# Kernel optimization log

Hardware: AMD Instinct MI355X
Metric: run time of the kernel (lower is better)

The kernel has to match this reference:

```python
import jax, jax.numpy as jnp
from jax import lax
import numpy as np

D_MODEL = 1024
BATCH = 16
SEQ = 256
DEPTH = 4
DEC_BATCH = 2
DEC_SEQ = 1024

GRID_W = 64
D_BRANCH = 512
D_POOL = D_BRANCH
POOL_WINDOWS = (2, 4, 8, 16)
N_POOL_GROUPS = 4
POOL_GROUP = D_POOL // N_POOL_GROUPS
D_SGU = D_BRANCH
N_SGU_GROUPS = 4
SGU_GROUP = D_SGU // N_SGU_GROUPS
CHUNK = 128
D_MLSTM = D_BRANCH
N_MLSTM_HEADS = 4
HEAD_DIM = D_MLSTM // N_MLSTM_HEADS
MLSTM_CHUNK = 64
N_BRANCH = 3
D_FF = 4 * D_MODEL
EPS = 1e-6
IN_WIDTHS = (D_POOL, D_SGU, D_SGU, D_MLSTM, D_MLSTM, D_MLSTM, D_MLSTM, 4 * N_MLSTM_HEADS)
D_IN = D_POOL + 2 * D_SGU + 4 * D_MLSTM + 4 * N_MLSTM_HEADS + N_BRANCH * D_MODEL


def rmsnorm(x, g):
    x32 = x.astype(jnp.float32)
    y = x32 * lax.rsqrt(jnp.mean(x32 * x32, axis=-1, keepdims=True) + EPS)
    return (y * g.astype(jnp.float32)).astype(x.dtype)


def centred_mean(x, w, axis):
    n = x.shape[axis]
    s = jnp.cumsum(x.astype(jnp.float32), axis=axis)
    pad = [(0, 0)] * x.ndim
    pad[axis] = (1, 0)
    s = jnp.pad(s, pad)
    t = jnp.arange(n)
    lo = jnp.clip(t - w // 2, 0, n)
    hi = jnp.clip(t + (w - w // 2), 0, n)
    total = jnp.take(s, hi, axis=axis) - jnp.take(s, lo, axis=axis)
    shape = [1] * x.ndim
    shape[axis] = n
    cnt = (hi - lo).astype(jnp.float32).reshape(shape)
    return total / cnt


def pool_branch(xp, w_pool, pool_scale, grid):
    B, T, _ = xp.shape
    groups = jnp.split(xp, N_POOL_GROUPS, axis=-1)
    outs = []
    for g, win in zip(groups, POOL_WINDOWS):
        if grid:
            rows = T // GRID_W
            gg = g.reshape(B, rows, GRID_W, POOL_GROUP)
            pooled = centred_mean(centred_mean(gg, win, 2), win, 1).reshape(B, T, POOL_GROUP)
        else:
            pooled = centred_mean(g, win, 1)
        outs.append(pooled - g.astype(jnp.float32))
    d = jnp.stack(outs, axis=2).astype(xp.dtype)
    y = jnp.einsum('btgc,gcd->btgd', d, w_pool).reshape(B, T, D_POOL)
    return y * pool_scale


def sgu_branch(u, v, g_sgu, w_sgu, b_sgu):
    B, T, _ = u.shape
    vn = rmsnorm(v, g_sgu).reshape(B, T // CHUNK, CHUNK, N_SGU_GROUPS, SGU_GROUP)
    mixed = jnp.einsum('gpq,bnqgc->bnpgc', w_sgu, vn) + jnp.swapaxes(b_sgu, 0, 1)[None, None, :, :, None]
    return u * mixed.reshape(B, T, D_SGU)


def mlstm_scan(q, k, v, i_pre, logf, C0, n0, m0):
    B, T, H, Dh = q.shape
    L = MLSTM_CHUNK
    nc = T // L

    def to_chunks(a):
        return jnp.moveaxis(a.reshape(B, nc, L, *a.shape[2:]), 1, 0)

    xs = (to_chunks(q), to_chunks(k), to_chunks(v), to_chunks(i_pre), to_chunks(logf))
    causal = jnp.tril(jnp.ones((L, L), dtype=bool))

    def step(carry, xc):
        C, n, m = carry
        qc, kc, vc, ic, fc = xc
        b = jnp.cumsum(fc, axis=1)
        dmat = b[:, :, None, :] - b[:, None, :, :] + ic[:, None, :, :]
        dmat = jnp.where(causal[None, :, :, None], dmat, -jnp.inf)
        inter = b + m[:, None, :]
        m_t = jnp.maximum(inter, jnp.max(dmat, axis=2))
        w_intra = jnp.exp(dmat - m_t[:, :, None, :])
        w_inter = jnp.exp(inter - m_t)
        s = jnp.einsum('bthd,bshd->btsh', qc, kc) * w_intra
        num = jnp.einsum('btsh,bshd->bthd', s, vc) + w_inter[..., None] * jnp.einsum('bthd,bhde->bthe', qc, C)
        den = jnp.sum(s, axis=2) + w_inter * jnp.einsum('bthd,bhd->bth', qc, n)
        h = num / jnp.maximum(jnp.abs(den), jnp.exp(-m_t))[..., None]
        bL = b[:, -1, :]
        m_new = m_t[:, -1, :]
        w_state = jnp.exp(bL[:, None, :] - b + ic - m_new[:, None, :])
        decay = jnp.exp(bL + m - m_new)
        C_new = decay[..., None, None] * C + jnp.einsum('bsh,bshd,bshe->bhde', w_state, kc, vc)
        n_new = decay[..., None] * n + jnp.einsum('bsh,bshd->bhd', w_state, kc)
        return (C_new, n_new, m_new), h

    (C, n, m), hs = lax.scan(step, (C0, n0, m0), xs)
    h = jnp.moveaxis(hs, 0, 1).reshape(B, T, H, Dh)
    return h, C, n, m


def mlstm_branch(q, k, v, o_pre, gate_pre, b_gates, g_mlstm, C0, n0, m0):
    B, T, _ = q.shape
    f32 = jnp.float32

    def heads(a):
        return a.astype(f32).reshape(B, T, N_MLSTM_HEADS, HEAD_DIM)

    qh, kh, vh = heads(q), heads(k) * (HEAD_DIM ** -0.5), heads(v)
    gp = gate_pre.astype(f32) + b_gates.astype(f32)
    i_f, i_b, f_f, f_b = jnp.split(gp, 4, axis=-1)
    logf_f = jax.nn.log_sigmoid(f_f)
    logf_b = jax.nn.log_sigmoid(f_b)
    C0, n0, m0 = C0.astype(f32), n0.astype(f32), m0.astype(f32)
    h_f, Cf, nf, mf = mlstm_scan(qh, kh, vh, i_f, logf_f, C0[:, 0], n0[:, 0], m0[:, 0])

    def flip(a):
        return jnp.flip(a, axis=1)

    h_b, Cb, nb, mb = mlstm_scan(flip(qh), flip(kh), flip(vh), flip(i_b), flip(logf_b), C0[:, 1], n0[:, 1], m0[:, 1])
    h = h_f + flip(h_b)
    h = h * lax.rsqrt(jnp.mean(h * h, axis=-1, keepdims=True) + EPS) * g_mlstm.astype(f32).reshape(N_MLSTM_HEADS, HEAD_DIM)
    y = jax.nn.sigmoid(o_pre.astype(f32)) * h.reshape(B, T, D_MLSTM)
    C_out = jnp.stack([Cf, Cb], axis=1)
    n_out = jnp.stack([nf, nb], axis=1)
    m_out = jnp.stack([mf, mb], axis=1)
    return y.astype(q.dtype), C_out, n_out, m_out


def trunk_layer(x, cond, grid, C0, n0, m0, w_ada, b_ada, g_norm1, g_norm2, w_in, b_gates, w_pool, pool_scale,
                g_sgu, w_sgu, b_sgu, g_mlstm, w_branch, w_out, w_ff1, w_ff2):
    B, T, _ = x.shape
    mod = (jax.nn.silu(cond) @ w_ada + b_ada)[:, None, :]
    sh1, sc1, gt1, sh2, sc2, gt2 = jnp.split(mod, 6, axis=-1)
    u = rmsnorm(x, g_norm1) * (1 + sc1) + sh1
    proj = u @ w_in
    points = np.cumsum(IN_WIDTHS).tolist()
    xp, su, sv, q, k, v, o_pre, gate_pre, br_pre = jnp.split(proj, points, axis=-1)
    y_a = pool_branch(xp, w_pool, pool_scale, grid)
    y_b = sgu_branch(su, sv, g_sgu, w_sgu, b_sgu)
    y_c, C_out, n_out, m_out = mlstm_branch(q, k, v, o_pre, gate_pre, b_gates, g_mlstm, C0, n0, m0)
    ys = jnp.stack([y_a.astype(x.dtype), y_b.astype(x.dtype), y_c.astype(x.dtype)], axis=2)
    branches = jnp.einsum('btrc,rcd->btrd', ys, w_branch)
    gates = jax.nn.sigmoid(br_pre).reshape(B, T, N_BRANCH, D_MODEL)
    merged = jnp.sum(gates * branches, axis=2)
    x = x + gt1 * (merged @ w_out)
    u2 = rmsnorm(x, g_norm2) * (1 + sc2) + sh2
    x = x + gt2 * (jnp.square(jax.nn.relu(u2 @ w_ff1)) @ w_ff2)
    return x, C_out, n_out, m_out


def setup_inputs(seed: int = 0) -> dict:
    key = jax.random.key(seed)
    ks = jax.random.split(key, 25)
    f32 = jnp.float32
    H, Dh, D = N_MLSTM_HEADS, HEAD_DIM, D_MODEL

    def nrm(k, shape, s):
        return jax.random.normal(k, shape, f32) * s

    f_bias = 3.0 + 3.0 * jnp.linspace(0.0, 1.0, H, dtype=f32)
    b_i = nrm(ks[12], (DEPTH, 2 * H), 0.1)
    b_f = jnp.tile(f_bias, 2)[None, :] + nrm(ks[13], (DEPTH, 2 * H), 0.1)
    return {
        "x_prompt": nrm(ks[0], (BATCH, SEQ, D), 1.0),
        "x_sample": nrm(ks[1], (DEC_BATCH, DEC_SEQ, D), 1.0),
        "state_C": nrm(ks[2], (DEC_BATCH, DEPTH, 2, H, Dh, Dh), 0.1),
        "state_n": nrm(ks[3], (DEC_BATCH, DEPTH, 2, H, Dh), 0.1),
        "state_m": 1.0 + nrm(ks[4], (DEC_BATCH, DEPTH, 2, H), 0.5),
        "c": nrm(ks[5], (DEC_BATCH, D), 1.0),
        "c_ctx": nrm(ks[6], (D,), 1.0),
        "w_ada": nrm(ks[7], (DEPTH, D, 6 * D), 0.5 * D ** -0.5),
        "b_ada": nrm(ks[8], (DEPTH, 6 * D), 0.01),
        "g_norm1": 1.0 + nrm(ks[9], (DEPTH, D), 0.05),
        "g_norm2": 1.0 + nrm(ks[10], (DEPTH, D), 0.05),
        "w_in": nrm(ks[11], (DEPTH, D, D_IN), D ** -0.5),
        "b_gates": jnp.concatenate([b_i, b_f], axis=-1),
        "w_pool": nrm(ks[14], (DEPTH, N_POOL_GROUPS, POOL_GROUP, POOL_GROUP), POOL_GROUP ** -0.5),
        "pool_scale": 1.0 + nrm(ks[15], (DEPTH, D_POOL), 0.1),
        "g_sgu": 1.0 + nrm(ks[16], (DEPTH, D_SGU), 0.05),
        "w_sgu": nrm(ks[17], (DEPTH, N_SGU_GROUPS, CHUNK, CHUNK), CHUNK ** -0.5),
        "b_sgu": 1.0 + nrm(ks[18], (DEPTH, N_SGU_GROUPS, CHUNK), 0.1),
        "g_mlstm": 1.0 + nrm(ks[19], (DEPTH, D_MLSTM), 0.05),
        "w_branch": nrm(ks[20], (DEPTH, N_BRANCH, D_BRANCH, D), D_BRANCH ** -0.5),
        "w_out": nrm(ks[21], (DEPTH, D, D), D ** -0.5),
        "w_ff1": nrm(ks[22], (DEPTH, D, D_FF), D ** -0.5),
        "w_ff2": nrm(ks[23], (DEPTH, D_FF, D), D_FF ** -0.5),
        "g_final": 1.0 + nrm(ks[24], (D,), 0.05),
    }


def reference(x_prompt, x_sample, state_C, state_n, state_m, c, c_ctx, w_ada, b_ada, g_norm1, g_norm2, w_in,
              b_gates, w_pool, pool_scale, g_sgu, w_sgu, b_sgu, g_mlstm, w_branch, w_out, w_ff1, w_ff2, g_final):
    B = x_prompt.shape[0]
    H, Dh = N_MLSTM_HEADS, HEAD_DIM
    ctx_cond = c_ctx[None, :]
    C_zero = jnp.zeros((B, 2, H, Dh, Dh), jnp.float32)
    n_zero = jnp.zeros((B, 2, H, Dh), jnp.float32)
    m_zero = jnp.zeros((B, 2, H), jnp.float32)
    xc, xs = x_prompt, x_sample
    new_C, new_n, new_m = [], [], []
    for l in range(DEPTH):
        lp = (w_ada[l], b_ada[l], g_norm1[l], g_norm2[l], w_in[l], b_gates[l], w_pool[l], pool_scale[l],
              g_sgu[l], w_sgu[l], b_sgu[l], g_mlstm[l], w_branch[l], w_out[l], w_ff1[l], w_ff2[l])
        xc, C_l, n_l, m_l = trunk_layer(xc, ctx_cond, False, C_zero, n_zero, m_zero, *lp)
        new_C.append(C_l)
        new_n.append(n_l)
        new_m.append(m_l)
        xs, _, _, _ = trunk_layer(xs, c, True, state_C[:, l], state_n[:, l], state_m[:, l], *lp)
    y_prompt = rmsnorm(xc, g_final)
    y_sample = rmsnorm(xs, g_final)
    new_C = jnp.stack(new_C, axis=1)
    new_n = jnp.stack(new_n, axis=1)
    new_m = jnp.stack(new_m, axis=1)
    return (y_prompt, y_sample, new_C, new_n, new_m)
```

## Files before the change

kernel.hip:

```cpp
#ifndef CPU_EMU
#include <hip/hip_runtime.h>
#include <cstdio>
#endif
#include <math.h>
#include <stddef.h>
#include <string.h>

#ifndef DM
#define DM 1024
#define NB_CTX 16
#define T_CTX 256
#define DEPTH 4
#define NB_LAT 2
#define T_LAT 1024
#define GRID_W 64
#define DB 512
#endif
#define NG 4
#define GRP (DB / NG)
#define SGU_CHUNK 128
#define NH 4
#define DH (DB / NH)
#define LCH 64
#define DFF (4 * DM)
// ... 12 lines not shown
#define C_V (5 * DB)
#define C_O (6 * DB)
#define C_G (7 * DB)
#define C_BR (7 * DB)
#define PJ (7 * DB + 3 * DM)
#define NIN_PAD (PJ + 256)
typedef unsigned short bf16_t;

#ifdef CPU_EMU
#define NAIVE_ONLY(n) (n)
#else
#define NAIVE_ONLY(n) ((size_t)64)
#endif
constexpr size_t al256(size_t b) { return (b + 255) / 256 * 256; }
constexpr size_t OFF_CNT = 16384;
constexpr size_t OFF_BAR_END = OFF_CNT + (size_t)2 * DEPTH * (NROW / 128) * 256 + al256((size_t)3 * DEPTH * ((NROW / 256) * (DM / 256)) * 4);
constexpr size_t OFF_mod = OFF_BAR_END;
constexpr size_t END_mod = OFF_mod + al256(((size_t)DEPTH * 3 * 6 * DM) * 4);
constexpr size_t OFF_x = END_mod;
constexpr size_t END_x = OFF_x + al256(((size_t)NROW * DM) * 4);
constexpr size_t OFF_gate_pre = END_x;
constexpr size_t END_gate_pre = OFF_gate_pre + al256(((size_t)NROW * 16) * 4);
constexpr size_t END_mergedf = END_gate_pre;
constexpr size_t OFF_dbuf = END_mergedf;
constexpr size_t END_dbuf = OFF_dbuf + al256(((size_t)NROW * DB) * 4);
constexpr size_t OFF_vn = END_dbuf;
constexpr size_t END_vn = OFF_vn + al256(((size_t)NROW * DB) * 4);
constexpr size_t OFF_Cloc = END_vn;
constexpr size_t END_Cloc = OFF_Cloc + al256(((size_t)2 * NH * NCHK * DH * DH) * 4);
constexpr size_t OFF_nloc = END_Cloc;
constexpr size_t END_nloc = OFF_nloc + al256(((size_t)2 * NH * NCHK * DH) * 4);
// ... 111 lines not shown
    __device__ __forceinline__ bf16_t* Wt_ff2() const { return (bf16_t*)(ws + OFF_Wt_ff2); }
    __device__ __forceinline__ bf16_t* u() const { return (bf16_t*)(ws + OFF_u); }
    __device__ __forceinline__ bf16_t* proj() const { return (bf16_t*)(ws + OFF_proj); }
    __device__ __forceinline__ bf16_t* ys() const { return (bf16_t*)(ws + OFF_ys); }
    __device__ __forceinline__ bf16_t* merged() const { return (bf16_t*)(ws + OFF_merged); }
    __device__ __forceinline__ bf16_t* hff() const { return (bf16_t*)(ws + OFF_hff); }
    __device__ __forceinline__ bf16_t* CprevT() const { return (bf16_t*)(ws + OFF_CprevT); }
    __device__ __forceinline__ float* nprev() const { return (float*)(ws + OFF_nprev); }
    __device__ __forceinline__ bf16_t* dbf() const { return (bf16_t*)(ws + OFF_dbf); }
    __device__ __forceinline__ bf16_t* Wt_pool() const { return (bf16_t*)(ws + OFF_Wt_pool); }
    __device__ __forceinline__ float* ssq() const { return (float*)(ws + OFF_ssq); }
    __device__ __forceinline__ float* gsc() const { return (float*)(ws + OFF_gsc); }
    __device__ __forceinline__ bf16_t* VTg() const { return (bf16_t*)(ws + OFF_VTg); }
    __device__ __forceinline__ float* hbc() const { return (float*)(ws + OFF_hbc); }
    __device__ __forceinline__ unsigned* cnt() const { return (unsigned*)(ws + OFF_CNT); }
};
#ifdef CPU_EMU
static inline unsigned f_as_u(float f) { unsigned u; memcpy(&u, &f, 4); return u; }
static inline float u_as_f(unsigned u) { float f; memcpy(&f, &u, 4); return f; }
#else
__device__ __forceinline__ unsigned f_as_u(float f) { return __float_as_uint(f); }
__device__ __forceinline__ float u_as_f(unsigned u) { return __uint_as_float(u); }
#endif
__device__ __forceinline__ bf16_t f2bf(float f) { unsigned u = f_as_u(f); u += 0x7FFFu + ((u >> 16) & 1u); return (bf16_t)(u >> 16); }
__device__ __forceinline__ float bf2f(bf16_t b) { return u_as_f(((unsigned)b) << 16); }
#define PRJ(row, col) bf2f(p.proj()[(size_t)(row) * PJ + (col)])

__device__ __forceinline__ float sigmoidf_(float x) { return 1.0f / (1.0f + expf(-x)); }
__device__ __forceinline__ float logsigmoidf_(float x) { return fminf(x, 0.0f) - log1pf(expf(-fabsf(x))); }
__device__ __forceinline__ int cond_of_row(int r) { return r < R_CTX ? 0 : 1 + (r - R_CTX) / T_LAT; }
// ... 952 lines not shown
#pragma unroll
    for (int i = 0; i < 2; ++i) { const int d0 = (wave * 2 + i) * 8;
        const u32x4 vv = *(const u32x4*)(p.proj() + (size_t)(c0 + lane) * PJ + C_V + h * DH + d0);
        const unsigned vw[4] = {vv.x, vv.y, vv.z, vv.w};
#pragma unroll
        for (int j = 0; j < 4; ++j) { VT[(d0 + 2 * j) * ML_LD + lane] = (bf16_t)(vw[j] & 0xffffu); VT[(d0 + 2 * j + 1) * ML_LD + lane] = (bf16_t)(vw[j] >> 16); }
        if constexpr (WITH_K) {
            const u32x4 kv = *(const u32x4*)(p.proj() + (size_t)(c0 + lane) * PJ + C_K + h * DH + d0);
            const unsigned kw[4] = {kv.x, kv.y, kv.z, kv.w}; const float w0 = wl[lane], w1 = wl[64 + lane];
#pragma unroll
            for (int j = 0; j < 4; ++j) { const float a = bflo(kw[j]), b = bfhi(kw[j]);
                KT[(d0 + 2 * j) * ML_LD + lane] = f2bf(a * w0); KT[(d0 + 2 * j + 1) * ML_LD + lane] = f2bf(b * w0);
                KT[(DH + d0 + 2 * j) * ML_LD + lane] = f2bf(a * w1); KT[(DH + d0 + 2 * j + 1) * ML_LD + lane] = f2bf(b * w1); }
        } }
}
__device__ __forceinline__ void unit_ml_cloc(const P& p, int l, int unit, LAS unsigned char* lds) {
    int tid = threadIdx.x; asm volatile("" : "+v"(tid));
    const int wave = __builtin_amdgcn_readfirstlane(tid >> 6), lane = tid & 63, fr = lane & 15, fq = lane >> 4;
    const int h = unit % NH, gc = unit / NH, c0 = gc * LCH;
    LAS float* wl = (LAS float*)lds;
    LAS bf16_t* VT = (LAS bf16_t*)(lds + 512);
    LAS bf16_t* KT = VT + DH * ML_LD;
    if (wave < 2) { const int dir = wave; float b, g; gate_lane(p, l, h, c0 + lane, dir, lane, b, g);
        const float total = __shfl(b, dir == 0 ? 63 : 0, 64), gmax = wred_max(g);
        wl[dir * 64 + lane] = expf(g - gmax) * 0.08838834764831845f;
        const float pm = wscan_max(g, lane, dir); float* gs = p.gsc() + IDX_DHR(dir, h, c0 + lane); gs[0] = b; gs[(size_t)2 * NH * NROW] = g; gs[(size_t)4 * NH * NROW] = pm;
        if (lane == 0) { p.bL()[IDX_DHC(dir, h, gc)] = total; p.Mloc()[IDX_DHC(dir, h, gc)] = total + gmax; } }
    __syncthreads();
    ml_stage_T<true>(p, h, c0, wave, lane, VT, KT, wl);
    __syncthreads();
    if (tid < 256) { const int dir = tid >> 7, d = tid & 127; float s = 0.f; const LAS bf16_t* r = KT + (dir * DH + d) * ML_LD;
#pragma unroll 8
        for (int j = 0; j < 64; ++j) s += bf2f(r[j]);
        p.nloc()[IDX_DHC(dir, h, gc) * DH + d] = s; }
    { const int e = tid >> 2, sg = (tid & 3) * 16; const LAS bf16_t* r = VT + e * ML_LD + sg; bf16_t* o = p.VTg() + ((size_t)(h * NCHK + gc) * DH + e) * LCH + sg;
      *(u32x4*)o = *(const LAS u32x4*)r; *(u32x4*)(o + 8) = *(const LAS u32x4*)(r + 8); }
#pragma unroll 1
    for (int dir = 0; dir < 2; ++dir) {
        f32x4 acc[8];
#pragma unroll
        for (int i = 0; i < 8; ++i) acc[i] = (f32x4){0.f, 0.f, 0.f, 0.f};
#pragma unroll
        for (int ks = 0; ks < 2; ++ks) { const bf16x8 a = *(const LAS bf16x8*)(VT + (16 * wave + fr) * ML_LD + 32 * ks + 8 * fq);
#pragma unroll
            for (int dt = 0; dt < 8; ++dt) { const bf16x8 b = *(const LAS bf16x8*)(KT + (dir * DH + 16 * dt + fr) * ML_LD + 32 * ks + 8 * fq); acc[dt] = MFMA16(b, a, acc[dt]); } }
        bf16_t* o = (bf16_t*)p.Cloc() + (IDX_DHC(dir, h, gc) * DH + 16 * wave + fr) * DH + 4 * fq;
#pragma unroll
        for (int dt = 0; dt < 8; ++dt) { u32x2 w; w.x = pk_bf16(acc[dt][0], acc[dt][1]); w.y = pk_bf16(acc[dt][2], acc[dt][3]); *(u32x2*)(o + 16 * dt) = w; }
    }
    __syncthreads();
}
struct ScanItem { int e, d, dir, h, sl; };
template <bool CTX> __device__ __forceinline__ ScanItem scan_decode(size_t i) { constexpr int NS = CTX ? NB_CTX : NB_LAT; ScanItem s; s.d = (int)(i % (DH / 4)) * 4; s.e = (int)((i / (DH / 4)) % DH); const size_t j = i / ((size_t)DH * DH / 4); s.sl = (int)(j % NS); s.h = (int)((j / NS) % NH); s.dir = (int)(j / (NS * NH)); return s; }
template <int NC, bool CTX> __device__ __forceinline__ void scan_load(const P& p, const ScanItem& it, u32x2 (&cl)[NC], float (&bLv)[NC], float (&mlv)[NC]) {
    const int gc0 = seq_start(CTX ? it.sl : NB_CTX + it.sl) / LCH;
#pragma unroll
    for (int jj = 0; jj < NC; ++jj) { const int gc = gc0 + (it.dir == 0 ? jj : NC - 1 - jj); const size_t ci = IDX_DHC(it.dir, it.h, gc);
        bLv[jj] = p.bL()[ci]; mlv[jj] = p.Mloc()[ci]; cl[jj] = *(const u32x2*)((const bf16_t*)p.Cloc() + (ci * DH + it.e) * DH + it.d); }
}
template <int NC, bool CTX> __device__ __forceinline__ void scan_run(const P& p, int l, const ScanItem& it, const u32x2 (&cl)[NC], const float (&bLv)[NC], const float (&mlv)[NC], f32x4& C, f32x4& n, float& m) {
    const int gc0 = seq_start(CTX ? it.sl : NB_CTX + it.sl) / LCH; const int e = it.e, d = it.d;
#pragma unroll
    for (int jj = 0; jj < NC; ++jj) {
        const int gc = gc0 + (it.dir == 0 ? jj : NC - 1 - jj); const size_t ci = IDX_DHC(it.dir, it.h, gc);
        const float mnew = fmaxf(bLv[jj] + m, mlv[jj]); const float dec = __expf(bLv[jj] + m - mnew), sc = __expf(mlv[jj] - mnew);
// ... 102 lines not shown
    for (int i = 0; i < 4; ++i) gm[i] = *(const f32x4*)(p.g_mlstm() + (size_t)l * DB + h * DH + 16 * (4 * wh + i) + 4 * fq);
    float q2 = 0.f;
#pragma unroll
    for (int i = 0; i < 4; ++i) q2 += hs[i][0] * hs[i][0] + hs[i][1] * hs[i][1] + hs[i][2] * hs[i][2] + hs[i][3] * hs[i][3];
    q2 += __shfl_xor(q2, 16, 64); q2 += __shfl_xor(q2, 32, 64);
    if (fq == 0) ssq[wh * 64 + t] = q2;
    __syncthreads();
    const float rstd = 1.0f / sqrtf((ssq[t] + ssq[64 + t]) * (1.0f / DH) + EPSF);
#pragma unroll
    for (int i = 0; i < 4; ++i) { const int e = 16 * (4 * wh + i) + 4 * fq;
        const float o0 = bflo(ow[i].x), o1 = bfhi(ow[i].x), o2 = bflo(ow[i].y), o3 = bfhi(ow[i].y);
        const float y0 = hs[i][0] * rstd * gm[i][0] * __builtin_amdgcn_rcpf(1.0f + __expf(-o0)), y1 = hs[i][1] * rstd * gm[i][1] * __builtin_amdgcn_rcpf(1.0f + __expf(-o1)), y2 = hs[i][2] * rstd * gm[i][2] * __builtin_amdgcn_rcpf(1.0f + __expf(-o2)), y3 = hs[i][3] * rstd * gm[i][3] * __builtin_amdgcn_rcpf(1.0f + __expf(-o3));
        u32x2 w; w.x = pk_bf16(y0, y1); w.y = pk_bf16(y2, y3); *(u32x2*)(p.ys() + row * 3 * DB + 2 * DB + h * DH + e) = w; }
    __syncthreads();
}
#endif
#ifndef CPU_EMU
#define SQ_LD 136
__device__ __forceinline__ void unit_ml_seq(const P& p, int l, int unit, LAS unsigned char* lds) {
    int tid = threadIdx.x; asm volatile("" : "+v"(tid));
    const int wave = __builtin_amdgcn_readfirstlane(tid >> 6), lane = tid & 63, fr = lane & 15, fq = lane >> 4;
    const int dir = unit & 1, h = (unit >> 1) & (NH - 1), b = unit / (2 * NH), r0 = b * T_CTX;
    constexpr int NCQ = T_CTX / LCH;
    LAS float* nst = (LAS float*)lds;
    LAS float* DEC = nst + 256;
    LAS float* GB = (LAS float*)(lds + 2048);
    LAS float* GG = GB + NCQ * 64;
    LAS float* GP = GG + NCQ * 64;
    LAS float* EM = GP + NCQ * 64;
    LAS float* WS = EM + NCQ * 64;
    LAS float* GT = WS + NCQ * 64; LAS float* GM = GT + NCQ;
    LAS bf16_t* VT = (LAS bf16_t*)(lds + 8192);
    LAS bf16_t* KT = VT + DH * ML_LD;
    LAS bf16_t* SS = KT + DH * ML_LD;
// ... 59 lines not shown
#pragma unroll
            for (int ks = 0; ks < 4; ++ks)
#pragma unroll
                for (int i = 0; i < 4; ++i) { const bf16x8 cf = *(const LAS bf16x8*)(CTl + (16 * (4 * wh + i) + fr) * SQ_LD + 32 * ks + 8 * fq); a2[i] = MFMA16(cf, qf[ks], a2[i]); }
            float qn = 0.f;
#pragma unroll
            for (int ks = 0; ks < 4; ++ks) { const LAS float* np = nst + (jj & 1) * DH + 32 * ks + 8 * fq; const f32x4 n0 = *(const LAS f32x4*)np, n1 = *(const LAS f32x4*)(np + 4); const u32x4 qv = __builtin_bit_cast(u32x4, qf[ks]);
                qn += bflo(qv.x) * n0[0] + bfhi(qv.x) * n0[1] + bflo(qv.y) * n0[2] + bfhi(qv.y) * n0[3] + bflo(qv.z) * n1[0] + bfhi(qv.z) * n1[1] + bflo(qv.w) * n1[2] + bfhi(qv.w) * n1[3]; }
            qn += __shfl_xor(qn, 16, 64); qn += __shfl_xor(qn, 32, 64);
            if (jj + 1 < NCQ) SQ_LOAD(jj + 1);
            float rs = 0.f;
            { const u32x4 s0 = *(const LAS u32x4*)(SS + t * ML_LD + 16 * fq), s1 = *(const LAS u32x4*)(SS + t * ML_LD + 16 * fq + 8);
                rs = bflo(s0.x) + bfhi(s0.x) + bflo(s0.y) + bfhi(s0.y) + bflo(s0.z) + bfhi(s0.z) + bflo(s0.w) + bfhi(s0.w) + bflo(s1.x) + bfhi(s1.x) + bflo(s1.y) + bfhi(s1.y) + bflo(s1.z) + bfhi(s1.z) + bflo(s1.w) + bfhi(s1.w); }
            rs += __shfl_xor(rs, 16, 64); rs += __shfl_xor(rs, 32, 64);
            const float wi = GP[jj * 64 + t]; const float den = rs + wi * qn; const float inv = 1.0f / fmaxf(fabsf(den), EM[jj * 64 + t]);
            float* ho = hb + (size_t)(c0 + t) * DB + 4 * fq;
#pragma unroll
            for (int i = 0; i < 4; ++i) *(f32x4*)(ho + 16 * (4 * wh + i)) = (a1[i] + wi * a2[i]) * inv;
        }
        const float decay = DEC[jj];
#pragma unroll
        for (int dt = 0; dt < 8; ++dt) cacc[dt] = cacc[dt] * decay;
#pragma unroll
        for (int ks = 0; ks < 2; ++ks) { const bf16x8 a = *(const LAS bf16x8*)(VT + (16 * wave + fr) * ML_LD + 32 * ks + 8 * fq);
#pragma unroll
            for (int dt = 0; dt < 8; ++dt) { const bf16x8 bb = *(const LAS bf16x8*)(KT + (16 * dt + fr) * ML_LD + 32 * ks + 8 * fq); cacc[dt] = MFMA16(bb, a, cacc[dt]); } }
        if (tid < DH) { float s = 0.f; const LAS bf16_t* r = KT + tid * ML_LD;
#pragma unroll
            for (int j4 = 0; j4 < 8; ++j4) { const u32x4 v = *(const LAS u32x4*)(r + 8 * j4); s += (bflo(v.x) + bfhi(v.x)) + (bflo(v.y) + bfhi(v.y)) + (bflo(v.z) + bfhi(v.z)) + (bflo(v.w) + bfhi(v.w)); }
            nst[((jj + 1) & 1) * DH + tid] = decay * nst[(jj & 1) * DH + tid] + s; }
        __syncthreads();
    }
#undef SQ_LOAD
    __syncthreads();
    { LAS float* T = (LAS float*)(lds + 8192);
#pragma unroll
      for (int dt = 0; dt < 8; ++dt)
#pragma unroll
          for (int j = 0; j < 4; ++j) T[(16 * wave + fr) * 129 + 16 * dt + 4 * fq + j] = cacc[dt][j];
      __syncthreads();
      const size_t base = (((size_t)b * DEPTH + l) * 2 + dir) * NH + h;
      float* oC = p.out + (size_t)NROW * DM; float* on = oC + (size_t)NB_CTX * DEPTH * 2 * NH * DH * DH; float* om = on + (size_t)NB_CTX * DEPTH * 2 * NH * DH;
      const int d = tid >> 2, es = (tid & 3) * 32;
#pragma unroll
      for (int k = 0; k < 8; ++k) { f32x4 v; v[0] = T[(es + 4 * k) * 129 + d]; v[1] = T[(es + 4 * k + 1) * 129 + d]; v[2] = T[(es + 4 * k + 2) * 129 + d]; v[3] = T[(es + 4 * k + 3) * 129 + d];
          *(f32x4*)(oC + (base * DH + d) * DH + es + 4 * k) = v; }
      if (tid < DH) on[base * DH + tid] = nst[(NCQ & 1) * DH + tid];
      if (tid == 0) om[base] = DEC[NCQ]; }
    __syncthreads();
}
__device__ __forceinline__ void phase_ctx_fin(const P& p, int l, int cu, int ncu) {
    int tid = threadIdx.x; asm volatile("" : "+v"(tid));
    const int wave = tid >> 6, lane = tid & 63, c = 8 * lane;
    const f32x4 g0 = *(const f32x4*)(p.g_mlstm() + (size_t)l * DB + c), g1 = *(const f32x4*)(p.g_mlstm() + (size_t)l * DB + c + 4);
    for (int r = (cu * 8 + wave) * 2; r < R_CTX; r += ncu * 16) {
        f32x4 v[2][2]; u32x4 ow[2];
#pragma unroll
        for (int k = 0; k < 2; ++k) { const float* h0 = p.hbc() + (size_t)(r + k) * DB + c; const float* h1 = h0 + (size_t)R_CTX * DB;
            v[k][0] = *(const f32x4*)h0 + *(const f32x4*)h1; v[k][1] = *(const f32x4*)(h0 + 4) + *(const f32x4*)(h1 + 4); ow[k] = *(const u32x4*)(p.proj() + (size_t)(r + k) * PJ + C_O + c); }
#pragma unroll
        for (int k = 0; k < 2; ++k) { float ss = 0.f;
#pragma unroll
            for (int j = 0; j < 4; ++j) ss += v[k][0][j] * v[k][0][j] + v[k][1][j] * v[k][1][j];
// ... 193 lines not shown
            for (int i = 0; i < DM / 256; ++i) v[q][i] = *(const f32x4*)(xr + (i * 64 + lane) * 4); } }
#pragma unroll
        for (int q = 0; q < 3; ++q) { const int r = r0 + q * stride; if (r < NROW) { float ss = 0.f;
#pragma unroll
            for (int i = 0; i < DM / 256; ++i) { *(f32x4*)(p.x() + (size_t)r * DM + (i * 64 + lane) * 4) = v[q][i]; ss += v[q][i][0] * v[q][i][0] + v[q][i][1] * v[q][i][1] + v[q][i][2] * v[q][i][2] + v[q][i][3] * v[q][i][3]; }
#pragma unroll
            for (int off = 32; off >= 1; off >>= 1) ss += __shfl_xor(ss, off, 64);
            const float rs = 1.0f / sqrtf(ss * (1.0f / DM) + EPSF);
            const float* g = p.g_norm1() + (size_t)l * DM; const float* md = p.mod() + ((size_t)l * 3 + cond_of_row(r)) * 6 * DM;
#pragma unroll
            for (int i = 0; i < DM / 256; ++i) { const int k = (i * 64 + lane) * 4; const f32x4 o = v[q][i] * rs * *(const f32x4*)(g + k) * (*(const f32x4*)(md + DM + k) + 1.0f) + *(const f32x4*)(md + k);
                u32x2 w; w.x = pk_bf16(o[0], o[1]); w.y = pk_bf16(o[2], o[3]); *(u32x2*)(p.u() + (size_t)r * DM + k) = w; } } }
    }
}
#define N_MOD_BLK (DEPTH * (6 * DM / 128))
__device__ __forceinline__ void unit_mod(const P& p, int unit, LAS unsigned char* lds) {
    int tid = threadIdx.x; asm volatile("" : "+v"(tid));
    const int l = unit / (6 * DM / 128), j0 = (unit % (6 * DM / 128)) * 128; const int j4 = tid & 31, ks = tid >> 5, k0 = ks * (DM / 16);
    LAS float* R = (LAS float*)lds;
    const float* w = p.w_ada() + ((size_t)l * DM + k0) * 6 * DM + j0 + j4 * 4;
    f32x4 a0 = {0.f, 0.f, 0.f, 0.f}, a1 = a0, a2 = a0;
#pragma unroll 4
    for (int k = 0; k < DM / 16; ++k) { const f32x4 wv = *(const f32x4*)(w + (size_t)k * 6 * DM);
        const float c0 = p.c_ctx()[k0 + k], c1 = p.c()[k0 + k], c2 = p.c()[DM + k0 + k];
        a0 = a0 + wv * (c0 / (1.0f + expf(-c0))); a1 = a1 + wv * (c1 / (1.0f + expf(-c1))); a2 = a2 + wv * (c2 / (1.0f + expf(-c2))); }
    *(LAS f32x4*)(R + (ks * 3 + 0) * 128 + j4 * 4) = a0; *(LAS f32x4*)(R + (ks * 3 + 1) * 128 + j4 * 4) = a1; *(LAS f32x4*)(R + (ks * 3 + 2) * 128 + j4 * 4) = a2;
    __syncthreads();
    if (tid < 384) { const int ci = tid >> 7, j = tid & 127; float s = p.b_ada()[(size_t)l * 6 * DM + j0 + j];
#pragma unroll
        for (int q = 0; q < 16; ++q) s += R[(q * 3 + ci) * 128 + j];
// ... 76 lines not shown
    pg8::Order S; S.init(g.M, g.N, g.nZ, (int)gridDim.x, (int)blockIdx.x);
    pg8::Epi<MODE> E{p, l};
    pg8::gemm_phase<pg8::Epi<MODE>, pg8::Order, true, true, false>(lds + STAGE_OFF, g, S, E);
}
__global__ void __launch_bounds__(NTHR, 2) mega(Args a) {
    extern __shared__ __attribute__((aligned(16))) unsigned char lds_[];
    LAS unsigned char* lds = (LAS unsigned char*)lds_;
    volatile LAS unsigned* st = (volatile LAS unsigned*)lds;
    if (threadIdx.x < 4) st[threadIdx.x] = 0u;
    __syncthreads();
    if (threadIdx.x < 24) ((LAS unsigned long long*)(lds + IN_TAB_OFF))[threadIdx.x] = (unsigned long long)a.in[threadIdx.x];
    __syncthreads();
    XcdBarrier bar = xcd_barrier_post(a.bar, st);
    const P p = a.p;
    for (int u_ = blockIdx.x; u_ < N_MOD_BLK; u_ += gridDim.x) unit_mod(p, u_, lds + STAGE_OFF);
    conv_layer(p, 0, 0, CONV_ITEMS, (int)blockIdx.x, (int)gridDim.x, lds + STAGE_OFF); BAR();
#pragma unroll 1
    for (int l = 0; l < DEPTH; ++l) {
        if (l == 0) { phase_norm(p, 0, 3); BAR(); }
        run_gemm<0>(p, l, lds); BAR();
        { const int c = blockIdx.x, G = gridDim.x; constexpr int NSEQU = NB_CTX * NH * 2, LAT0 = (R_CTX / LCH) * NH, NLATU = (R_LAT / LCH) * NH;
          if (c < NSEQU) unit_ml_seq(p, l, c, lds + STAGE_OFF);
          else { int k = c - NSEQU;
              asm volatile("" : "+s"(k)); unit_ml_cloc(p, l, LAT0 + k, lds + STAGE_OFF);
              asm volatile("" : "+s"(k)); unit_pool2(p, l, k, lds + STAGE_OFF);
#pragma unroll 1
              for (int q = 0; q < 2; ++q) { asm volatile("" : "+s"(k)); if (q == 0 || k < 64) unit_sgu(p, l, q * 128 + k, lds + STAGE_OFF); } }
          BAR();
          phase_scan(p, l, lds + STAGE_OFF);
          BAR();
          if (c < NLATU) unit_ml_out(p, l, LAT0 + c, lds + STAGE_OFF); else phase_ctx_fin(p, l, c - NLATU, G - NLATU);
          BAR(); }
        run_gemm128<1>(p, l, lds); BAR();
        run_gemm128<2>(p, l, lds); BAR();
        run_gemm<3>(p, l, lds); BAR();
        run_gemm128<4>(p, l, lds); BAR();
    }
}
#endif

extern "C" void kernel_launch(void* const* d_in, const int* in_sizes, int n_in, void* d_out, int out_size, void* d_ws, size_t ws_size, hipStream_t stream) {
#ifndef CPU_EMU
    static int grid = 0;
    if (grid == 0) {
        int dev = 0, cus = 0, per_cu = 0;
        (void)hipGetDevice(&dev); (void)hipDeviceGetAttribute(&cus, hipDeviceAttributeMultiprocessorCount, dev);
// ... 47 lines not shown
```

Measured before the change: 1.715 ms.

## Replace mLSTM scan and finalisation barriers with per-group flag synchronisation

Removes two grid-wide barriers and the separate inter-chunk scan phase from each layer's mLSTM stage. Latent chunk units now publish their local states with atomic stores and bump a per-(sequence, head) counter. A new output unit waits for all 16 chunks of its group and combines the prior chunk states directly with stabiliser weights. Context units pair forward and backward directions through flags and do the head RMSNorm and output gating themselves instead of a later finalisation phase. The cost is spin-waits that rely on all blocks being co-resident, redundant recombination work per chunk, and an extra transposed bf16 copy of the cached initial state.

New measurement: 1.654 ms. 1.04x faster.

```diff
diff --git a/kernel.hip b/kernel.hip
--- a/kernel.hip
+++ b/kernel.hip
@@ -50,7 +50,8 @@
 #endif
 constexpr size_t al256(size_t b) { return (b + 255) / 256 * 256; }
 constexpr size_t OFF_CNT = 16384;
-constexpr size_t OFF_BAR_END = OFF_CNT + (size_t)2 * DEPTH * (NROW / 128) * 256 + al256((size_t)3 * DEPTH * ((NROW / 256) * (DM / 256)) * 4);
+constexpr size_t OFF_MIXF = OFF_CNT + (size_t)2 * DEPTH * (NROW / 128) * 256 + al256((size_t)3 * DEPTH * ((NROW / 256) * (DM / 256)) * 4);
+constexpr size_t OFF_BAR_END = OFF_MIXF + (size_t)DEPTH * 144 * 64;
 constexpr size_t OFF_mod = OFF_BAR_END;
 constexpr size_t END_mod = OFF_mod + al256(((size_t)DEPTH * 3 * 6 * DM) * 4);
 constexpr size_t OFF_x = END_mod;
@@ -192,6 +193,8 @@
     __device__ __forceinline__ bf16_t* VTg() const { return (bf16_t*)(ws + OFF_VTg); }
     __device__ __forceinline__ float* hbc() const { return (float*)(ws + OFF_hbc); }
     __device__ __forceinline__ unsigned* cnt() const { return (unsigned*)(ws + OFF_CNT); }
+    __device__ __forceinline__ unsigned* mixf() const { return (unsigned*)(ws + OFF_MIXF); }
+    __device__ __forceinline__ bf16_t* C0T() const { return (bf16_t*)(ws + OFF_CprevT); }
 };
 #ifdef CPU_EMU
 static inline unsigned f_as_u(float f) { unsigned u; memcpy(&u, &f, 4); return u; }
@@ -1174,7 +1177,7 @@
                 KT[(DH + d0 + 2 * j) * ML_LD + lane] = f2bf(a * w1); KT[(DH + d0 + 2 * j + 1) * ML_LD + lane] = f2bf(b * w1); }
         } }
 }
-__device__ __forceinline__ void unit_ml_cloc(const P& p, int l, int unit, LAS unsigned char* lds) {
+__device__ __forceinline__ void unit_ml_cloc(const P& p, int l, int unit, LAS unsigned char* lds, unsigned* cntw) {
     int tid = threadIdx.x; asm volatile("" : "+v"(tid));
     const int wave = __builtin_amdgcn_readfirstlane(tid >> 6), lane = tid & 63, fr = lane & 15, fq = lane >> 4;
     const int h = unit % NH, gc = unit / NH, c0 = gc * LCH;
@@ -1185,14 +1188,14 @@
         const float total = __shfl(b, dir == 0 ? 63 : 0, 64), gmax = wred_max(g);
         wl[dir * 64 + lane] = expf(g - gmax) * 0.08838834764831845f;
         const float pm = wscan_max(g, lane, dir); float* gs = p.gsc() + IDX_DHR(dir, h, c0 + lane); gs[0] = b; gs[(size_t)2 * NH * NROW] = g; gs[(size_t)4 * NH * NROW] = pm;
-        if (lane == 0) { p.bL()[IDX_DHC(dir, h, gc)] = total; p.Mloc()[IDX_DHC(dir, h, gc)] = total + gmax; } }
+        if (lane == 0) { __hip_atomic_store(p.bL() + IDX_DHC(dir, h, gc), total, __ATOMIC_RELAXED, __HIP_MEMORY_SCOPE_AGENT); __hip_atomic_store(p.Mloc() + IDX_DHC(dir, h, gc), total + gmax, __ATOMIC_RELAXED, __HIP_MEMORY_SCOPE_AGENT); } }
     __syncthreads();
     ml_stage_T<true>(p, h, c0, wave, lane, VT, KT, wl);
     __syncthreads();
     if (tid < 256) { const int dir = tid >> 7, d = tid & 127; float s = 0.f; const LAS bf16_t* r = KT + (dir * DH + d) * ML_LD;
 #pragma unroll 8
         for (int j = 0; j < 64; ++j) s += bf2f(r[j]);
-        p.nloc()[IDX_DHC(dir, h, gc) * DH + d] = s; }
+        __hip_atomic_store(p.nloc() + IDX_DHC(dir, h, gc) * DH + d, s, __ATOMIC_RELAXED, __HIP_MEMORY_SCOPE_AGENT); }
     { const int e = tid >> 2, sg = (tid & 3) * 16; const LAS bf16_t* r = VT + e * ML_LD + sg; bf16_t* o = p.VTg() + ((size_t)(h * NCHK + gc) * DH + e) * LCH + sg;
       *(u32x4*)o = *(const LAS u32x4*)r; *(u32x4*)(o + 8) = *(const LAS u32x4*)(r + 8); }
 #pragma unroll 1
@@ -1206,9 +1209,12 @@
             for (int dt = 0; dt < 8; ++dt) { const bf16x8 b = *(const LAS bf16x8*)(KT + (dir * DH + 16 * dt + fr) * ML_LD + 32 * ks + 8 * fq); acc[dt] = MFMA16(b, a, acc[dt]); } }
         bf16_t* o = (bf16_t*)p.Cloc() + (IDX_DHC(dir, h, gc) * DH + 16 * wave + fr) * DH + 4 * fq;
 #pragma unroll
-        for (int dt = 0; dt < 8; ++dt) { u32x2 w; w.x = pk_bf16(acc[dt][0], acc[dt][1]); w.y = pk_bf16(acc[dt][2], acc[dt][3]); *(u32x2*)(o + 16 * dt) = w; }
-    }
-    __syncthreads();
+        for (int dt = 0; dt < 8; ++dt) { const unsigned long long w = (unsigned long long)pk_bf16(acc[dt][0], acc[dt][1]) | ((unsigned long long)pk_bf16(acc[dt][2], acc[dt][3]) << 32);
+            __hip_atomic_store((unsigned long long*)(o + 16 * dt), w, __ATOMIC_RELAXED, __HIP_MEMORY_SCOPE_AGENT); }
+    }
+    asm volatile("s_waitcnt vmcnt(0)" ::: "memory");
+    __syncthreads();
+    if (tid == 0) __hip_atomic_fetch_add(cntw, 1u, __ATOMIC_RELAXED, __HIP_MEMORY_SCOPE_AGENT);
 }
 struct ScanItem { int e, d, dir, h, sl; };
 template <bool CTX> __device__ __forceinline__ ScanItem scan_decode(size_t i) { constexpr int NS = CTX ? NB_CTX : NB_LAT; ScanItem s; s.d = (int)(i % (DH / 4)) * 4; s.e = (int)((i / (DH / 4)) % DH); const size_t j = i / ((size_t)DH * DH / 4); s.sl = (int)(j % NS); s.h = (int)((j / NS) % NH); s.dir = (int)(j / (NS * NH)); return s; }
@@ -1341,10 +1347,161 @@
         u32x2 w; w.x = pk_bf16(y0, y1); w.y = pk_bf16(y2, y3); *(u32x2*)(p.ys() + row * 3 * DB + 2 * DB + h * DH + e) = w; }
     __syncthreads();
 }
+#define CT_LD 136
+typedef float f32x2 __attribute__((ext_vector_type(2)));
+__device__ __forceinline__ void unit_ml_out2(const P& p, int l, int sl, int h, int jc, LAS unsigned char* lds, unsigned* cntw) {
+    int tid = threadIdx.x; asm volatile("" : "+v"(tid));
+    const int wave = __builtin_amdgcn_readfirstlane(tid >> 6), lane = tid & 63, fr = lane & 15, fq = lane >> 4;
+    const int gc0 = (R_CTX + sl * T_LAT) / LCH, gc = gc0 + jc, c0 = gc * LCH;
+    LAS float* ssq = (LAS float*)lds;
+    LAS float* cf = (LAS float*)(lds + 512);
+    LAS float* npv = (LAS float*)(lds + 1024);
+    LAS bf16_t* VT = (LAS bf16_t*)(lds + 2048);
+    LAS bf16_t* SS = VT + DH * ML_LD;
+    LAS bf16_t* CT = SS + 2 * 64 * ML_LD;
+    if (tid == 0) { unsigned sp = 0; while (__hip_atomic_load(cntw, __ATOMIC_RELAXED, __HIP_MEMORY_SCOPE_AGENT) < 16u) { __builtin_amdgcn_s_sleep(2); if (++sp > (1u << 22)) break; }
+        __builtin_amdgcn_fence(__ATOMIC_ACQUIRE, "agent"); asm volatile("s_waitcnt vmcnt(0)" ::: "memory"); }
+    __syncthreads();
+    const size_t sbase = (((size_t)sl * DEPTH + l) * 2) * NH + h;
+    if (wave < 2) { const int dir = wave, o = lane & 15; const size_t ci = IDX_DHC(dir, h, gc0 + o);
+        const float bl = p.bL()[ci], ml = p.Mloc()[ci], m0 = p.state_m()[sbase + dir * NH];
+        const bool act = dir == 0 ? (o < jc) : (o > jc);
+        float sb = 0.f, tot = 0.f;
+#pragma unroll
+        for (int i = 0; i < 16; ++i) { const float bi = __shfl(bl, i, 64); const bool ai = dir == 0 ? (i < jc) : (i > jc); const bool later = dir == 0 ? (i > o) : (i < o);
+            tot += ai ? bi : 0.f; sb += (ai && later) ? bi : 0.f; }
+        const float a = act ? ml + sb : -3.0e38f, a0 = m0 + tot;
+        const float mp = fmaxf(wred_max(a), a0);
+        if (lane < 16) cf[dir * 32 + o] = act ? __expf(a - mp) : 0.f;
+        if (lane == 0) { cf[dir * 32 + 16] = __expf(a0 - mp); cf[dir * 32 + 17] = mp; } }
+    __syncthreads();
+    if (tid < 256) { const int dir = tid >> 7, d = tid & 127; float s = cf[dir * 32 + 16] * p.state_n()[(sbase + dir * NH) * DH + d];
+#pragma unroll
+        for (int o = 0; o < 16; ++o) s += cf[dir * 32 + o] * p.nloc()[IDX_DHC(dir, h, gc0 + o) * DH + d];
+        npv[tid] = s; }
+    {
+        f32x2 a0[4][4], a1[4][4];
+#pragma unroll
+        for (int q = 0; q < 4; ++q)
+#pragma unroll
+            for (int w = 0; w < 4; ++w) { a0[q][w] = (f32x2){0.f, 0.f}; a1[q][w] = (f32x2){0.f, 0.f}; }
+        const int e_ = tid >> 4, d8 = (tid & 15) * 8;
+        const bf16_t* CL = (const bf16_t*)p.Cloc() + (size_t)e_ * DH + d8;
+#define OUT2_FMA(acc, wgt, vv) do { const unsigned w_[4] = {(vv).x, (vv).y, (vv).z, (vv).w}; _Pragma("unroll") for (int w = 0; w < 4; ++w) acc[w] = acc[w] + (f32x2){bflo(w_[w]), bfhi(w_[w])} * (wgt); } while (0)
+#pragma unroll 1
+        for (int ob = 0; ob < 16; ob += 4) {
+            u32x4 v[4][4];
+#pragma unroll
+            for (int oo = 0; oo < 4; ++oo) { const int o = ob + oo; const bf16_t* src = CL + IDX_DHC(o > jc ? 1 : 0, h, gc0 + o) * DH * DH;
+#pragma unroll
+                for (int q = 0; q < 4; ++q) v[oo][q] = *(const u32x4*)(src + (size_t)q * 32 * DH); }
+#pragma unroll
+            for (int oo = 0; oo < 4; ++oo) { const int o = ob + oo;
+                if (o < jc) { const float wg = cf[o];
+#pragma unroll
+                    for (int q = 0; q < 4; ++q) OUT2_FMA(a0[q], wg, v[oo][q]); }
+                else { const float wg = cf[32 + o];
+#pragma unroll
+                    for (int q = 0; q < 4; ++q) OUT2_FMA(a1[q], wg, v[oo][q]); } }
+        }
+        { const bf16_t* s0 = p.C0T() + (sbase * DH + e_) * DH + d8; const bf16_t* s1 = s0 + (size_t)NH * DH * DH; u32x4 v0[4], v1[4];
+#pragma unroll
+          for (int q = 0; q < 4; ++q) { v0[q] = *(const u32x4*)(s0 + (size_t)q * 32 * DH); v1[q] = *(const u32x4*)(s1 + (size_t)q * 32 * DH); }
+          const float w0 = cf[16], w1 = cf[48];
+#pragma unroll
+          for (int q = 0; q < 4; ++q) { OUT2_FMA(a0[q], w0, v0[q]); OUT2_FMA(a1[q], w1, v1[q]); } }
+#undef OUT2_FMA
+#pragma unroll
+        for (int q = 0; q < 4; ++q) { u32x4 w0, w1;
+            w0.x = pk_bf16(a0[q][0].x, a0[q][0].y); w0.y = pk_bf16(a0[q][1].x, a0[q][1].y); w0.z = pk_bf16(a0[q][2].x, a0[q][2].y); w0.w = pk_bf16(a0[q][3].x, a0[q][3].y);
+            w1.x = pk_bf16(a1[q][0].x, a1[q][0].y); w1.y = pk_bf16(a1[q][1].x, a1[q][1].y); w1.z = pk_bf16(a1[q][2].x, a1[q][2].y); w1.w = pk_bf16(a1[q][3].x, a1[q][3].y);
+            *(LAS u32x4*)(CT + (e_ + 32 * q) * CT_LD + d8) = w0; *(LAS u32x4*)(CT + (DH + e_ + 32 * q) * CT_LD + d8) = w1; }
+    }
+    __syncthreads();
+    const bf16_t* Q = p.proj() + (size_t)c0 * PJ + C_Q + h * DH; const bf16_t* K = p.proj() + (size_t)c0 * PJ + C_K + h * DH;
+    const int tt = wave & 3, wh = wave >> 2, t = 16 * tt + fr; const size_t row = (size_t)c0 + t;
+    bf16x8 qf[4], kf[2][4];
+#pragma unroll
+    for (int ks = 0; ks < 4; ++ks) { qf[ks] = *(const bf16x8*)(Q + (size_t)t * PJ + 32 * ks + 8 * fq);
+#pragma unroll
+        for (int i = 0; i < 2; ++i) kf[i][ks] = *(const bf16x8*)(K + (size_t)(16 * (2 * wh + i) + fr) * PJ + 32 * ks + 8 * fq); }
+    { const int e = tid >> 2, sg = (tid & 3) * 16; const bf16_t* o = p.VTg() + ((size_t)(h * NCHK + gc) * DH + e) * LCH + sg; const u32x4 v0 = *(const u32x4*)o, v1 = *(const u32x4*)(o + 8);
+      *(LAS u32x4*)(VT + e * ML_LD + sg) = v0; *(LAS u32x4*)(VT + e * ML_LD + sg + 8) = v1; }
+    float rowterm[2], winter[2], emt[2], qn[2]; f32x4 colterm[2][2];
+#pragma unroll
+    for (int dir = 0; dir < 2; ++dir) { const float* gs = p.gsc() + IDX_DHR(dir, h, row); const float bt = gs[0], pmt = gs[(size_t)4 * NH * NROW]; const float mprev = cf[dir * 32 + 17];
+        const float mt = bt + fmaxf(mprev, pmt); rowterm[dir] = bt - mt; winter[dir] = __expf(bt + mprev - mt); emt[dir] = __expf(-mt);
+#pragma unroll
+        for (int i = 0; i < 2; ++i) colterm[dir][i] = *(const f32x4*)(p.gsc() + (size_t)2 * NH * NROW + IDX_DHR(dir, h, c0 + 16 * (2 * wh + i) + 4 * fq));
+        const LAS float* np = npv + dir * DH + 8 * fq; float s = 0.f;
+#pragma unroll
+        for (int ks = 0; ks < 4; ++ks) { const f32x4 n0 = *(const LAS f32x4*)(np + 32 * ks), n1 = *(const LAS f32x4*)(np + 32 * ks + 4); const u32x4 qv = __builtin_bit_cast(u32x4, qf[ks]);
+            s += bflo(qv.x) * n0[0] + bfhi(qv.x) * n0[1] + bflo(qv.y) * n0[2] + bfhi(qv.y) * n0[3] + bflo(qv.z) * n1[0] + bfhi(qv.z) * n1[1] + bflo(qv.w) * n1[2] + bfhi(qv.w) * n1[3]; }
+        s += __shfl_xor(s, 16, 64); s += __shfl_xor(s, 32, 64); qn[dir] = s; }
+    {
+        f32x4 sc[2] = {{0.f, 0.f, 0.f, 0.f}, {0.f, 0.f, 0.f, 0.f}};
+#pragma unroll
+        for (int ks = 0; ks < 4; ++ks)
+#pragma unroll
+            for (int i = 0; i < 2; ++i) sc[i] = MFMA16(kf[i][ks], qf[ks], sc[i]);
+#pragma unroll
+        for (int dir = 0; dir < 2; ++dir) {
+#pragma unroll
+            for (int i = 0; i < 2; ++i) { const int s0 = 16 * (2 * wh + i) + 4 * fq; float v[4];
+#pragma unroll
+                for (int j = 0; j < 4; ++j) { const int s = s0 + j; const bool ok = dir == 0 ? (s <= t) : (s >= t); v[j] = ok ? sc[i][j] * 0.08838834764831845f * __expf(rowterm[dir] + colterm[dir][i][j]) : 0.f; }
+                u32x2 w; w.x = pk_bf16(v[0], v[1]); w.y = pk_bf16(v[2], v[3]); *(LAS u32x2*)(SS + (dir * 64 + t) * ML_LD + s0) = w; } }
+    }
+    u32x2 ow[4];
+#pragma unroll
+    for (int i = 0; i < 4; ++i) ow[i] = *(const u32x2*)(p.proj() + row * PJ + C_O + h * DH + 16 * (4 * wh + i) + 4 * fq);
+    __syncthreads();
+    f32x4 hs[4];
+#pragma unroll
+    for (int i = 0; i < 4; ++i) hs[i] = (f32x4){0.f, 0.f, 0.f, 0.f};
+#pragma unroll
+    for (int dir = 0; dir < 2; ++dir) {
+        f32x4 a1[4], a2[4];
+#pragma unroll
+        for (int i = 0; i < 4; ++i) { a1[i] = (f32x4){0.f, 0.f, 0.f, 0.f}; a2[i] = (f32x4){0.f, 0.f, 0.f, 0.f}; }
+        const LAS bf16_t* Sd = SS + dir * 64 * ML_LD;
+#pragma unroll
+        for (int ks = 0; ks < 2; ++ks) { const bf16x8 sf = *(const LAS bf16x8*)(Sd + t * ML_LD + 32 * ks + 8 * fq);
+#pragma unroll
+            for (int i = 0; i < 4; ++i) { const bf16x8 vf = *(const LAS bf16x8*)(VT + (16 * (4 * wh + i) + fr) * ML_LD + 32 * ks + 8 * fq); a1[i] = MFMA16(vf, sf, a1[i]); } }
+#pragma unroll
+        for (int ks = 0; ks < 4; ++ks)
+#pragma unroll
+            for (int i = 0; i < 4; ++i) { const bf16x8 cfr = *(const LAS bf16x8*)(CT + (dir * DH + 16 * (4 * wh + i) + fr) * CT_LD + 32 * ks + 8 * fq); a2[i] = MFMA16(cfr, qf[ks], a2[i]); }
+        float rs = 0.f;
+        { const u32x4 s0 = *(const LAS u32x4*)(Sd + t * ML_LD + 16 * fq), s1 = *(const LAS u32x4*)(Sd + t * ML_LD + 16 * fq + 8);
+            rs = bflo(s0.x) + bfhi(s0.x) + bflo(s0.y) + bfhi(s0.y) + bflo(s0.z) + bfhi(s0.z) + bflo(s0.w) + bfhi(s0.w) + bflo(s1.x) + bfhi(s1.x) + bflo(s1.y) + bfhi(s1.y) + bflo(s1.z) + bfhi(s1.z) + bflo(s1.w) + bfhi(s1.w); }
+        rs += __shfl_xor(rs, 16, 64); rs += __shfl_xor(rs, 32, 64);
+        const float wi = winter[dir]; const float den = rs + wi * qn[dir]; const float inv = 1.0f / fmaxf(fabsf(den), emt[dir]);
+#pragma unroll
+        for (int i = 0; i < 4; ++i) hs[i] = hs[i] + (a1[i] + wi * a2[i]) * inv;
+    }
+    f32x4 gm[4];
+#pragma unroll
+    for (int i = 0; i < 4; ++i) gm[i] = *(const f32x4*)(p.g_mlstm() + (size_t)l * DB + h * DH + 16 * (4 * wh + i) + 4 * fq);
+    float q2 = 0.f;
+#pragma unroll
+    for (int i = 0; i < 4; ++i) q2 += hs[i][0] * hs[i][0] + hs[i][1] * hs[i][1] + hs[i][2] * hs[i][2] + hs[i][3] * hs[i][3];
+    q2 += __shfl_xor(q2, 16, 64); q2 += __shfl_xor(q2, 32, 64);
+    if (fq == 0) ssq[wh * 64 + t] = q2;
+    __syncthreads();
+    const float rstd = 1.0f / sqrtf((ssq[t] + ssq[64 + t]) * (1.0f / DH) + EPSF);
+#pragma unroll
+    for (int i = 0; i < 4; ++i) { const int e = 16 * (4 * wh + i) + 4 * fq;
+        const float o0 = bflo(ow[i].x), o1 = bfhi(ow[i].x), o2 = bflo(ow[i].y), o3 = bfhi(ow[i].y);
+        const float y0 = hs[i][0] * rstd * gm[i][0] * __builtin_amdgcn_rcpf(1.0f + __expf(-o0)), y1 = hs[i][1] * rstd * gm[i][1] * __builtin_amdgcn_rcpf(1.0f + __expf(-o1)), y2 = hs[i][2] * rstd * gm[i][2] * __builtin_amdgcn_rcpf(1.0f + __expf(-o2)), y3 = hs[i][3] * rstd * gm[i][3] * __builtin_amdgcn_rcpf(1.0f + __expf(-o3));
+        u32x2 w; w.x = pk_bf16(y0, y1); w.y = pk_bf16(y2, y3); *(u32x2*)(p.ys() + row * 3 * DB + 2 * DB + h * DH + e) = w; }
+    __syncthreads();
+}
 #endif
 #ifndef CPU_EMU
 #define SQ_LD 136
-__device__ __forceinline__ void unit_ml_seq(const P& p, int l, int unit, LAS unsigned char* lds) {
+__device__ __forceinline__ void unit_ml_seq(const P& p, int l, int unit, LAS unsigned char* lds, unsigned* flags) {
     int tid = threadIdx.x; asm volatile("" : "+v"(tid));
     const int wave = __builtin_amdgcn_readfirstlane(tid >> 6), lane = tid & 63, fr = lane & 15, fq = lane >> 4;
     const int dir = unit & 1, h = (unit >> 1) & (NH - 1), b = unit / (2 * NH), r0 = b * T_CTX;
@@ -1434,9 +1591,9 @@
                 rs = bflo(s0.x) + bfhi(s0.x) + bflo(s0.y) + bfhi(s0.y) + bflo(s0.z) + bfhi(s0.z) + bflo(s0.w) + bfhi(s0.w) + bflo(s1.x) + bfhi(s1.x) + bflo(s1.y) + bfhi(s1.y) + bflo(s1.z) + bfhi(s1.z) + bflo(s1.w) + bfhi(s1.w); }
             rs += __shfl_xor(rs, 16, 64); rs += __shfl_xor(rs, 32, 64);
             const float wi = GP[jj * 64 + t]; const float den = rs + wi * qn; const float inv = 1.0f / fmaxf(fabsf(den), EM[jj * 64 + t]);
-            float* ho = hb + (size_t)(c0 + t) * DB + 4 * fq;
-#pragma unroll
-            for (int i = 0; i < 4; ++i) *(f32x4*)(ho + 16 * (4 * wh + i)) = (a1[i] + wi * a2[i]) * inv;
+            const unsigned ho = (unsigned)(((c0 + t) * DB + 4 * fq) * 4);
+#pragma unroll
+            for (int i = 0; i < 4; ++i) { const f32x4 hv = (a1[i] + wi * a2[i]) * inv; pg8::st16_wt(hb, ho + 64u * (4 * wh + i), __builtin_bit_cast(u32x4, hv)); }
         }
         const float decay = DEC[jj];
 #pragma unroll
@@ -1452,7 +1609,9 @@
         __syncthreads();
     }
 #undef SQ_LOAD
-    __syncthreads();
+    asm volatile("s_waitcnt vmcnt(0)" ::: "memory");
+    __syncthreads();
+    if (tid == 0) __hip_atomic_store(flags + (size_t)unit * 16, 1u, __ATOMIC_RELAXED, __HIP_MEMORY_SCOPE_AGENT);
     { LAS float* T = (LAS float*)(lds + 8192);
 #pragma unroll
       for (int dt = 0; dt < 8; ++dt)
@@ -1467,6 +1626,28 @@
           *(f32x4*)(oC + (base * DH + d) * DH + es + 4 * k) = v; }
       if (tid < DH) on[base * DH + tid] = nst[(NCQ & 1) * DH + tid];
       if (tid == 0) om[base] = DEC[NCQ]; }
+    if (tid == 0) { unsigned sp = 0; while (__hip_atomic_load(flags + (size_t)(unit ^ 1) * 16, __ATOMIC_RELAXED, __HIP_MEMORY_SCOPE_AGENT) == 0u) { __builtin_amdgcn_s_sleep(2); if (++sp > (1u << 22)) break; }
+        __builtin_amdgcn_fence(__ATOMIC_ACQUIRE, "agent"); asm volatile("s_waitcnt vmcnt(0)" ::: "memory"); }
+    __syncthreads();
+    { const int c8 = h * DH + 8 * (lane & 15), rr = lane >> 4;
+      const f32x4 g0 = *(const f32x4*)(p.g_mlstm() + (size_t)l * DB + c8), g1 = *(const f32x4*)(p.g_mlstm() + (size_t)l * DB + c8 + 4);
+#pragma unroll 1
+      for (int it = 0; it < 4; it += 2) {
+          f32x4 v[2][2]; u32x4 ow[2];
+#pragma unroll
+          for (int k = 0; k < 2; ++k) { const size_t r = (size_t)r0 + dir * 128 + (it + k) * 32 + wave * 4 + rr; const float* h0 = p.hbc() + r * DB + c8; const float* h1 = h0 + (size_t)R_CTX * DB;
+              v[k][0] = *(const f32x4*)h0 + *(const f32x4*)h1; v[k][1] = *(const f32x4*)(h0 + 4) + *(const f32x4*)(h1 + 4); ow[k] = *(const u32x4*)(p.proj() + r * PJ + C_O + c8); }
+#pragma unroll
+          for (int k = 0; k < 2; ++k) { const size_t r = (size_t)r0 + dir * 128 + (it + k) * 32 + wave * 4 + rr; float ss = 0.f;
+#pragma unroll
+              for (int j = 0; j < 4; ++j) ss += v[k][0][j] * v[k][0][j] + v[k][1][j] * v[k][1][j];
+              ss += __shfl_xor(ss, 1, 64); ss += __shfl_xor(ss, 2, 64); ss += __shfl_xor(ss, 4, 64); ss += __shfl_xor(ss, 8, 64);
+              const float rs = 1.0f / sqrtf(ss * (1.0f / DH) + EPSF); const u32x4 o = ow[k]; const float og[8] = {bflo(o.x), bfhi(o.x), bflo(o.y), bfhi(o.y), bflo(o.z), bfhi(o.z), bflo(o.w), bfhi(o.w)};
+              float y[8];
+#pragma unroll
+              for (int j = 0; j < 4; ++j) { y[j] = v[k][0][j] * rs * g0[j] * __builtin_amdgcn_rcpf(1.0f + __expf(-og[j])); y[4 + j] = v[k][1][j] * rs * g1[j] * __builtin_amdgcn_rcpf(1.0f + __expf(-og[4 + j])); }
+              u32x4 w; w.x = pk_bf16(y[0], y[1]); w.y = pk_bf16(y[2], y[3]); w.z = pk_bf16(y[4], y[5]); w.w = pk_bf16(y[6], y[7]);
+              *(u32x4*)(p.ys() + r * 3 * DB + 2 * DB + c8) = w; } } }
     __syncthreads();
 }
 __device__ __forceinline__ void phase_ctx_fin(const P& p, int l, int cu, int ncu) {
@@ -1690,6 +1871,16 @@
     }
 }
 #define N_MOD_BLK (DEPTH * (6 * DM / 128))
+__device__ __forceinline__ void phase_c0t(const P& p) {
+    int t_ = threadIdx.x; asm volatile("" : "+v"(t_));
+    constexpr size_t NI = (size_t)NB_LAT * DEPTH * 2 * NH * (DH / 8) * DH;
+    for (size_t i = (size_t)blockIdx.x * NTHR + t_; i < NI; i += (size_t)gridDim.x * NTHR) { const int e = (int)(i & (DH - 1)), d8 = (int)((i / DH) % (DH / 8)) * 8; const size_t mat = i / ((size_t)DH * DH / 8);
+        const float* s = p.state_C() + (mat * DH + d8) * DH + e; float v[8];
+#pragma unroll
+        for (int j = 0; j < 8; ++j) v[j] = s[(size_t)j * DH];
+        u32x4 w; w.x = pk_bf16(v[0], v[1]); w.y = pk_bf16(v[2], v[3]); w.z = pk_bf16(v[4], v[5]); w.w = pk_bf16(v[6], v[7]);
+        *(u32x4*)(p.C0T() + (mat * DH + e) * DH + d8) = w; }
+}
 __device__ __forceinline__ void unit_mod(const P& p, int unit, LAS unsigned char* lds) {
     int tid = threadIdx.x; asm volatile("" : "+v"(tid));
     const int l = unit / (6 * DM / 128), j0 = (unit % (6 * DM / 128)) * 128; const int j4 = tid & 31, ks = tid >> 5, k0 = ks * (DM / 16);
@@ -1796,22 +1987,21 @@
     XcdBarrier bar = xcd_barrier_post(a.bar, st);
     const P p = a.p;
     for (int u_ = blockIdx.x; u_ < N_MOD_BLK; u_ += gridDim.x) unit_mod(p, u_, lds + STAGE_OFF);
+    phase_c0t(p);
     conv_layer(p, 0, 0, CONV_ITEMS, (int)blockIdx.x, (int)gridDim.x, lds + STAGE_OFF); BAR();
 #pragma unroll 1
     for (int l = 0; l < DEPTH; ++l) {
         if (l == 0) { phase_norm(p, 0, 3); BAR(); }
         run_gemm<0>(p, l, lds); BAR();
-        { const int c = blockIdx.x, G = gridDim.x; constexpr int NSEQU = NB_CTX * NH * 2, LAT0 = (R_CTX / LCH) * NH, NLATU = (R_LAT / LCH) * NH;
-          if (c < NSEQU) unit_ml_seq(p, l, c, lds + STAGE_OFF);
+        { const int c = blockIdx.x; constexpr int NSEQU = NB_CTX * NH * 2;
+          unsigned* mf = p.mixf() + (size_t)l * 144 * 16;
+          if (c < NSEQU) unit_ml_seq(p, l, c, lds + STAGE_OFF, mf);
           else { int k = c - NSEQU;
-              asm volatile("" : "+s"(k)); unit_ml_cloc(p, l, LAT0 + k, lds + STAGE_OFF);
+              asm volatile("" : "+s"(k)); { const int g = k & 7, jc = k >> 3; unit_ml_cloc(p, l, ((R_CTX + (g >> 2) * T_LAT) / LCH + jc) * NH + (g & 3), lds + STAGE_OFF, mf + (size_t)(NSEQU + g) * 16); }
               asm volatile("" : "+s"(k)); unit_pool2(p, l, k, lds + STAGE_OFF);
 #pragma unroll 1
-              for (int q = 0; q < 2; ++q) { asm volatile("" : "+s"(k)); if (q == 0 || k < 64) unit_sgu(p, l, q * 128 + k, lds + STAGE_OFF); } }
-          BAR();
-          phase_scan(p, l, lds + STAGE_OFF);
-          BAR();
-          if (c < NLATU) unit_ml_out(p, l, LAT0 + c, lds + STAGE_OFF); else phase_ctx_fin(p, l, c - NLATU, G - NLATU);
+              for (int q = 0; q < 2; ++q) { asm volatile("" : "+s"(k)); if (q == 0 || k < 64) unit_sgu(p, l, q * 128 + k, lds + STAGE_OFF); }
+              asm volatile("" : "+s"(k)); { const int g = k & 7, jc = k >> 3; unit_ml_out2(p, l, g >> 2, g & 3, jc, lds + STAGE_OFF, mf + (size_t)(NSEQU + g) * 16); } }
           BAR(); }
         run_gemm128<1>(p, l, lds); BAR();
         run_gemm128<2>(p, l, lds); BAR();
```
